# Kernel optimization log

Measured on AMD Instinct MI355X. Metric: run time of the kernel, lower is better.

## Reference

```python
"""Hybrid bidirectional encoder layer (Hymba-style parallel head groups) applied to two request batches with shared weights.

Per layer (pre-RMSNorm, plain residual adds):
  x = x + 0.5 * SwiGLU_1(rmsnorm(x))                      # macaron first half-step FFN
  h = rmsnorm(x); p = h @ w_in                              # ONE combined input projection
  p -> [A: q(8 heads) k,v(2 kv heads)] [B: q,k,v (8 heads)]
  A: windowed GQA (+-128 tokens) with learned per-head sink logit, banded blocks
  B: LongNet dilated attention, branches (w,d) = (128,1),(512,4),(2048,16), keys gathered by stride,
     branches merged per position/head weighted by their softmax denominators
  x = x + w_out @ concat(rmsnorm(A), rmsnorm(B))            # ONE output projection
  x = x + 0.5 * SwiGLU_2(rmsnorm(x))                      # macaron second half-step FFN
final rmsnorm.
Inputs: x_prompt (BATCH, SEQ, D_MODEL), x_sample (DEC_BATCH, DEC_SEQ, D_MODEL), weights.
Outputs: (y_prompt (BATCH, SEQ, D_MODEL), y_sample (DEC_BATCH, DEC_SEQ, D_MODEL)).
"""
import jax, jax.numpy as jnp
from jax import lax

D_MODEL = 1024
BATCH = 16
SEQ = 4096
DEPTH = 1
DEC_BATCH = 8
DEC_SEQ = 4096

HEAD_DIM = 64
N_MIX_HEADS = D_MODEL // HEAD_DIM
A_Q_HEADS = N_MIX_HEADS // 2
A_KV_HEADS = 2
A_GROUP = A_Q_HEADS // A_KV_HEADS
A_HALF_WINDOW = 128
A_BLOCK = 128
B_HEADS = N_MIX_HEADS - A_Q_HEADS
B_PAIRS = ((128, 1), (512, 4), (2048, 16))
B_BLOCK = 64
A_WIDTH = A_Q_HEADS * HEAD_DIM
A_KV_WIDTH = A_KV_HEADS * HEAD_DIM
B_WIDTH = B_HEADS * HEAD_DIM
IN_WIDTH = A_WIDTH + 2 * A_KV_WIDTH + 3 * B_WIDTH
MIX_WIDTH = A_WIDTH + B_WIDTH
D_FF = ((8 * D_MODEL // 3 + 255) // 256) * 256
ROPE_THETA = 500000.0
ROPE_DIM = HEAD_DIM // 4
NORM_EPS = 1e-6
NEG_INF = -1e30


def rmsnorm(x, g):
    xf = x.astype(jnp.float32)
    y = xf * lax.rsqrt(jnp.mean(xf * xf, axis=-1, keepdims=True) + NORM_EPS) * g.astype(jnp.float32)
    return y.astype(x.dtype)


def swiglu(x, w_gate, w_up, w_down):
    return (jax.nn.silu(x @ w_gate) * (x @ w_up)) @ w_down


def partial_rotary(x, pos):
    half = ROPE_DIM // 2
    inv = jnp.power(jnp.float32(ROPE_THETA), -jnp.arange(half, dtype=jnp.float32) * (2.0 / ROPE_DIM))
    ang = pos.astype(jnp.float32)[:, None] * inv[None, :]
    cos = jnp.cos(ang)[None, :, None, :]
    sin = jnp.sin(ang)[None, :, None, :]
    xf = x.astype(jnp.float32)
    x1, x2, rest = xf[..., :half], xf[..., half:ROPE_DIM], xf[..., ROPE_DIM:]
    out = jnp.concatenate([x1 * cos - x2 * sin, x2 * cos + x1 * sin, rest], axis=-1)
    return out.astype(x.dtype)


def banded_attention(q, k, v, half_window, block, sink=None):
    """Bidirectional sliding-window attention |i-j| <= half_window in banded blocks.
    q: (N, L, Hkv, G, Dh); k, v: (N, L, Hkv, Dh); sink: (Hkv, G) or None.
    Returns o (N, L, Hkv, G, Dh) and log-sum-exp of the scores (N, L, Hkv, G)."""
    n, L, hk, g, dh = q.shape
    nb = -(-L // block)
    Lp = nb * block
    q = jnp.pad(q, ((0, 0), (0, Lp - L), (0, 0), (0, 0), (0, 0)))
    kv_pad = ((0, 0), (block, block + Lp - L), (0, 0), (0, 0))
    k = jnp.pad(k, kv_pad)
    v = jnp.pad(v, kv_pad)
    qb = q.reshape(n, nb, block, hk, g, dh)

    def windows(t):
        return jnp.concatenate(
            [t[:, i * block:i * block + Lp].reshape(n, nb, block, hk, dh) for i in range(3)], axis=2)

    kb, vb = windows(k), windows(v)
    qpos = jnp.arange(nb)[:, None] * block + jnp.arange(block)[None, :]
    kpos = (jnp.arange(nb)[:, None] - 1) * block + jnp.arange(3 * block)[None, :]
    mask = (jnp.abs(kpos[:, None, :] - qpos[:, :, None]) <= half_window) & \
        ((kpos >= 0) & (kpos < L))[:, None, :]
    s = jnp.einsum('nbqhgd,nbkhd->nbhgqk', qb, kb, preferred_element_type=jnp.float32) * (dh ** -0.5)
    s = jnp.where(mask[None, :, None, None], s, NEG_INF)
    m = jnp.max(s, axis=-1)
    if sink is not None:
        sink_f = sink.astype(jnp.float32)[:, :, None]
        m = jnp.maximum(m, sink_f)
    e = jnp.exp(s - m[..., None])
    denom = jnp.sum(e, axis=-1)
    if sink is not None:
        denom = denom + jnp.exp(sink_f - m)
    p = (e / denom[..., None]).astype(v.dtype)
    o = jnp.einsum('nbhgqk,nbkhd->nbqhgd', p, vb).reshape(n, Lp, hk, g, dh)[:, :L]
    lse = (m + jnp.log(denom)).transpose(0, 1, 4, 2, 3).reshape(n, Lp, hk, g)[:, :L]
    return o, lse


def dilated_attention(q, k, v):
    """LongNet mixture of dilations, bidirectional. q, k, v: (N, S, H, Dh) -> (N, S, H, Dh)."""
    n, S, h, dh = q.shape
    outs, lses = [], []
    for window, d in B_PAIRS:
        hw = window // (2 * d)
        L = S // d

        def to_sub(t):
            return t.reshape(n, L, d, h, dh).transpose(0, 2, 1, 3, 4).reshape(n * d, L, h, dh)

        o, lse = banded_attention(to_sub(q)[:, :, :, None], to_sub(k), to_sub(v), hw, B_BLOCK)
        outs.append(o[:, :, :, 0].reshape(n, d, L, h, dh).transpose(0, 2, 1, 3, 4).reshape(n, S, h, dh))
        lses.append(lse[..., 0].reshape(n, d, L, h).transpose(0, 2, 1, 3).reshape(n, S, h))
    alpha = jax.nn.softmax(jnp.stack(lses, axis=0), axis=0)
    return jnp.einsum('gnsh,gnshd->nshd', alpha.astype(q.dtype), jnp.stack(outs, axis=0))


def token_mixer(h, w_in, a_sink, a_out_norm, b_out_norm, w_out):
    n, S, _ = h.shape
    pos = jnp.arange(S)
    proj = h @ w_in
    cuts = [A_WIDTH, A_WIDTH + A_KV_WIDTH, A_WIDTH + 2 * A_KV_WIDTH,
            A_WIDTH + 2 * A_KV_WIDTH + B_WIDTH, A_WIDTH + 2 * A_KV_WIDTH + 2 * B_WIDTH]
    aq, ak, av, bq, bk, bv = jnp.split(proj, cuts, axis=-1)
    aq = partial_rotary(aq.reshape(n, S, A_Q_HEADS, HEAD_DIM), pos).reshape(n, S, A_KV_HEADS, A_GROUP, HEAD_DIM)
    ak = partial_rotary(ak.reshape(n, S, A_KV_HEADS, HEAD_DIM), pos)
    av = av.reshape(n, S, A_KV_HEADS, HEAD_DIM)
    oa, _ = banded_attention(aq, ak, av, A_HALF_WINDOW, A_BLOCK, sink=a_sink)
    oa = oa.reshape(n, S, A_WIDTH)
    bq = partial_rotary(bq.reshape(n, S, B_HEADS, HEAD_DIM), pos)
    bk = partial_rotary(bk.reshape(n, S, B_HEADS, HEAD_DIM), pos)
    bv = bv.reshape(n, S, B_HEADS, HEAD_DIM)
    ob = dilated_attention(bq, bk, bv).reshape(n, S, B_WIDTH)
    merged = jnp.concatenate([rmsnorm(oa, a_out_norm), rmsnorm(ob, b_out_norm)], axis=-1)
    return merged @ w_out


def trunk(x, ffn1_norm, ffn1_w_gate, ffn1_w_up, ffn1_w_down, mix_norm, w_in, a_sink,
          a_out_norm, b_out_norm, w_out, ffn2_norm, ffn2_w_gate, ffn2_w_up, ffn2_w_down, final_norm):
    for l in range(DEPTH):
        x = x + 0.5 * swiglu(rmsnorm(x, ffn1_norm[l]), ffn1_w_gate[l], ffn1_w_up[l], ffn1_w_down[l])
        x = x + token_mixer(rmsnorm(x, mix_norm[l]), w_in[l], a_sink[l], a_out_norm[l], b_out_norm[l], w_out[l])
        x = x + 0.5 * swiglu(rmsnorm(x, ffn2_norm[l]), ffn2_w_gate[l], ffn2_w_up[l], ffn2_w_down[l])
    return rmsnorm(x, final_norm)


def setup_inputs(seed: int = 0) -> dict:
    key = jax.random.key(seed)
    ks = jax.random.split(key, 20)
    f32 = jnp.float32

    def w(k, shape, fan_in):
        return jax.random.normal(k, shape, f32) * (fan_in ** -0.5)

    def gain(k, shape):
        return 1.0 + 0.02 * jax.random.normal(k, shape, f32)

    return {
        'x_prompt': jax.random.normal(ks[0], (BATCH, SEQ, D_MODEL), f32),
        'x_sample': jax.random.normal(ks[1], (DEC_BATCH, DEC_SEQ, D_MODEL), f32),
        'ffn1_norm': gain(ks[2], (DEPTH, D_MODEL)),
        'ffn1_w_gate': w(ks[3], (DEPTH, D_MODEL, D_FF), D_MODEL),
        'ffn1_w_up': w(ks[4], (DEPTH, D_MODEL, D_FF), D_MODEL),
        'ffn1_w_down': w(ks[5], (DEPTH, D_FF, D_MODEL), D_FF),
        'mix_norm': gain(ks[6], (DEPTH, D_MODEL)),
        'w_in': w(ks[7], (DEPTH, D_MODEL, IN_WIDTH), D_MODEL),
        'a_sink': jax.random.normal(ks[8], (DEPTH, A_KV_HEADS, A_GROUP), f32),
        'a_out_norm': gain(ks[9], (DEPTH, A_WIDTH)),
        'b_out_norm': gain(ks[10], (DEPTH, B_WIDTH)),
        'w_out': w(ks[11], (DEPTH, MIX_WIDTH, D_MODEL), MIX_WIDTH),
        'ffn2_norm': gain(ks[12], (DEPTH, D_MODEL)),
        'ffn2_w_gate': w(ks[13], (DEPTH, D_MODEL, D_FF), D_MODEL),
        'ffn2_w_up': w(ks[14], (DEPTH, D_MODEL, D_FF), D_MODEL),
        'ffn2_w_down': w(ks[15], (DEPTH, D_FF, D_MODEL), D_FF),
        'final_norm': gain(ks[16], (D_MODEL,)),
    }


def reference(x_prompt, x_sample, ffn1_norm, ffn1_w_gate, ffn1_w_up, ffn1_w_down, mix_norm, w_in,
              a_sink, a_out_norm, b_out_norm, w_out, ffn2_norm, ffn2_w_gate, ffn2_w_up, ffn2_w_down,
              final_norm):
    y_prompt = trunk(x_prompt, ffn1_norm, ffn1_w_gate, ffn1_w_up, ffn1_w_down, mix_norm, w_in, a_sink,
                     a_out_norm, b_out_norm, w_out, ffn2_norm, ffn2_w_gate, ffn2_w_up, ffn2_w_down, final_norm)
    y_sample = trunk(x_sample, ffn1_norm, ffn1_w_gate, ffn1_w_up, ffn1_w_down, mix_norm, w_in, a_sink,
                     a_out_norm, b_out_norm, w_out, ffn2_norm, ffn2_w_gate, ffn2_w_up, ffn2_w_down, final_norm)
    return (y_prompt, y_sample)
```

## Files before the change

### kernel.hip

```cpp
#include <hip/hip_runtime.h>
#include <hip/hip_cooperative_groups.h>
#include <cstdio>
#include <cstdint>
namespace cg = cooperative_groups;
namespace pg8 {
#define PG8_LAS __attribute__((address_space(3)))
typedef unsigned short bf16_t;
typedef short bf16x8 __attribute__((ext_vector_type(8)));
typedef float f32x4 __attribute__((ext_vector_type(4)));
typedef unsigned u32x4 __attribute__((ext_vector_type(4)));
constexpr int BM = 256, BK = 64, HALF = 128, HTB = HALF * BK * 2  , STAGE_BYTES = 8 * HTB, NXCD = 8, WGM = 8;

__host__ __device__ __forceinline__ int lds_byte(int r, int c) { const int st = (r >> 4) * 2 + (c >> 5), rr = r & 15, cc = c & 31, ob = rr * 64 + cc * 2; return st * 1024 + (ob ^ (((ob >> 9) & 1) << 5)); }
__host__ __device__ __forceinline__ void stage_rc(int b, int& R, int& C) { const int st = b / 1024, sb = b % 1024, swz = sb ^ (((sb >> 9) & 1) << 5); R = (st >> 1) * 16 + swz / 64; C = (st & 1) * 32 + (swz % 64) / 2; }
__host__ __device__ __forceinline__ int perm32(int rho) { const int n = rho >> 4, i = rho & 15; return 8 * (i >> 2) + 4 * n + (i & 3); }

struct Unit { int pm, pn; };
struct Gemm { const bf16_t* A; const bf16_t* Bt; int M, N, K; };

struct StaticOrder {
    int nM, nN, nwg, G, c;
    __host__ __device__ void init(int M, int N, int G_, int c_) { nM = M / BM; nN = N / BM; nwg = nM * nN; G = G_; c = c_; }
    __host__ __device__ bool next(int i, Unit& u) const {
        const long L = (long)i * G + c; if (L >= nwg) return false;
        int wgid = (int)L; { const int q = nwg / NXCD, r = nwg % NXCD, xcd = wgid % NXCD, off = wgid / NXCD; wgid = (xcd < r ? xcd * (q + 1) : r * (q + 1) + (xcd - r) * q) + off; }
        const int nig = WGM * nN, gid = wgid / nig, fm = gid * WGM, gsz = (nM - fm) < WGM ? (nM - fm) : WGM;
        u.pm = fm + ((wgid % nig) % gsz); u.pn = (wgid % nig) / gsz; return true;
    }
    __device__ __forceinline__ void a_ready(const Unit&) const {}
    __device__ __forceinline__ void done(const Unit&) const {}
};
__device__ __forceinline__ unsigned cvt_pk_bf16(float lo, float hi) { unsigned r; asm volatile("v_cvt_pk_bf16_f32 %0, %1, %2" : "=v"(r) : "v"(lo), "v"(hi)); return r; }

__device__ __forceinline__ float silu_f(float x) { return x * __builtin_amdgcn_rcpf(1.0f + __builtin_amdgcn_exp2f(-1.4426950408889634f * x)); }
__device__ __forceinline__ float rstd_of(float ss) { return __builtin_amdgcn_rsqf(ss * (1.0f / 1024.0f) + 1e-6f); }

struct EpiGateUp {
    static constexpr bool PERM = true, AFTER_DRAIN = false;
    bf16_t* H; const float* ss;
    __device__ __forceinline__ void operator()(const f32x4 (&acc)[2][2][4][2], const Unit& u, int wr, int wc, int fr, int fq) const {
        const int row0 = u.pm * BM + wr * 64 + fr, hcol = u.pn * 128 + wc * 32 + fq * 8;
#pragma unroll
        for (int ai = 0; ai < 2; ++ai)
#pragma unroll
            for (int m = 0; m < 4; ++m) {
                const int row = row0 + ai * HALF + m * 16; const float rs = rstd_of(ss[row]);
                const f32x4 g0 = acc[ai][0][m][0] * rs, g1 = acc[ai][1][m][0] * rs, u0 = acc[ai][0][m][1] * rs, u1 = acc[ai][1][m][1] * rs;
                u32x4 w;
                w.x = cvt_pk_bf16(silu_f(g0[0]) * u0[0], silu_f(g0[1]) * u0[1]); w.y = cvt_pk_bf16(silu_f(g0[2]) * u0[2], silu_f(g0[3]) * u0[3]);
                w.z = cvt_pk_bf16(silu_f(g1[0]) * u1[0], silu_f(g1[1]) * u1[1]); w.w = cvt_pk_bf16(silu_f(g1[2]) * u1[2], silu_f(g1[3]) * u1[3]);
                *(u32x4*)(H + (size_t)row * 2816 + hcol) = w;
                asm volatile("" ::: "memory");
            }
    }
};

struct EpiResid {
    static constexpr bool PERM = true, AFTER_DRAIN = false;
    const float* res_lo; const float* res_hi; int split;
    float* out; bf16_t* xb; float* ssout; float alpha;
    __device__ __forceinline__ void operator()(const f32x4 (&acc)[2][2][4][2], const Unit& u, int wr, int wc, int fr, int fq) const {
        const int row0 = u.pm * BM + wr * 64 + fr, col0 = u.pn * BM + wc * 32 + fq * 8;
        const float* rbase = (u.pm * BM < split) ? res_lo : res_hi - (size_t)split * 1024;
#pragma unroll
        for (int ai = 0; ai < 2; ++ai)
#pragma unroll
            for (int m = 0; m < 4; ++m) {
                const int row = row0 + ai * HALF + m * 16; float s = 0.f;
#pragma unroll
                for (int bj = 0; bj < 2; ++bj) {
                    const size_t off = (size_t)row * 1024 + col0 + bj * HALF;
                    const f32x4 r0 = *(const f32x4*)(rbase + off), r1 = *(const f32x4*)(rbase + off + 4);
                    const f32x4 v0 = r0 + alpha * acc[ai][bj][m][0], v1 = r1 + alpha * acc[ai][bj][m][1];
                    *(f32x4*)(out + off) = v0; *(f32x4*)(out + off + 4) = v1;
                    if (xb) { u32x4 w; w.x = cvt_pk_bf16(v0[0], v0[1]); w.y = cvt_pk_bf16(v0[2], v0[3]); w.z = cvt_pk_bf16(v1[0], v1[1]); w.w = cvt_pk_bf16(v1[2], v1[3]); *(u32x4*)(xb + off) = w; }
                    s += (v0[0] * v0[0] + v0[1] * v0[1]) + (v0[2] * v0[2] + v0[3] * v0[3]) + (v1[0] * v1[0] + v1[1] * v1[1]) + (v1[2] * v1[2] + v1[3] * v1[3]);
                }
                s += __shfl_xor(s, 16); s += __shfl_xor(s, 32);
                if (fq == 0) atomicAdd(ssout + row, s);
                asm volatile("" ::: "memory");
            }
    }
};

struct EpiQkv {
    static constexpr bool PERM = true, AFTER_DRAIN = false;
    bf16_t* P; const float* ss; const float* rope;
    __device__ __forceinline__ void operator()(const f32x4 (&acc)[2][2][4][2], const Unit& u, int wr, int wc, int fr, int fq) const {
        const int row0 = u.pm * BM + wr * 64 + fr, col0 = u.pn * BM + wc * 32 + fq * 8; const int pn = u.pn;
        const bool isq = (pn <= 1) || (pn == 3) || (pn == 4);
        const float qs = isq ? 0.125f * 1.4426950408889634f : 1.0f;
#pragma unroll
        for (int ai = 0; ai < 2; ++ai)
#pragma unroll
            for (int m = 0; m < 4; ++m) {
                const int row = row0 + ai * HALF + m * 16; const float rs = rstd_of(ss[row]) * qs;
                const float* rp = rope + (size_t)(row & 4095) * 16;
#pragma unroll
                for (int bj = 0; bj < 2; ++bj) {
                    f32x4 v0 = acc[ai][bj][m][0] * rs, v1 = acc[ai][bj][m][1] * rs;
                    const bool rot = ((pn <= 6) && !(pn == 2 && bj == 1)) && ((wc & 1) == 0);
                    if (rot) {
                        const float sg = fq == 0 ? -1.0f : 1.0f; const bool act = fq < 2;
                        { f32x4 o0;
#pragma unroll
                          for (int j = 0; j < 4; ++j) o0[j] = __shfl_xor(v0[j], 16);
                          if (act) { const f32x4 c0 = *(const f32x4*)(rp), s0 = *(const f32x4*)(rp + 8); v0 = v0 * c0 + sg * (o0 * s0); } }
                        { f32x4 o1;
#pragma unroll
                          for (int j = 0; j < 4; ++j) o1[j] = __shfl_xor(v1[j], 16);
                          if (act) { const f32x4 c1 = *(const f32x4*)(rp + 4), s1 = *(const f32x4*)(rp + 12); v1 = v1 * c1 + sg * (o1 * s1); } }
                    }
                    u32x4 w; w.x = cvt_pk_bf16(v0[0], v0[1]); w.y = cvt_pk_bf16(v0[2], v0[3]); w.z = cvt_pk_bf16(v1[0], v1[1]); w.w = cvt_pk_bf16(v1[2], v1[3]);
                    *(u32x4*)(P + (size_t)row * 2304 + col0 + bj * HALF) = w;
                    asm volatile("" ::: "memory");
                }
            }
    }
};
template <class Epi, class Sched, bool ALIGN_EPI = false, bool SP2 = false>
__device__ __forceinline__ void gemm_phase(PG8_LAS unsigned char* lds, const Gemm g, const Sched& S, const Epi& E, const int tid) {
    const int  wid = __builtin_amdgcn_readfirstlane(tid >> 6), lane = tid & 63, wr = wid >> 2, wc = wid & 3, fr = lane & 15, fq = lane >> 4;
    const int K = g.K, nt = K / BK;
    unsigned voffA[2], voffB[2];
#pragma unroll
    for (int i = 0; i < 2; ++i) { int R, C; stage_rc(tid * 16 + i * 8192, R, C); const int Rb = Epi::PERM ? ((R & ~31) + perm32(R & 31)) : R;
        voffA[i] = (unsigned)(R * K + C) * 2u; voffB[i] = (unsigned)(Rb * K + C) * 2u; }
    const size_t kstep = (size_t)(BK * 2);
    const size_t hstep = (size_t)HALF * K * 2;
    const size_t tstep = 2 * hstep;
    const unsigned ldsw = (unsigned)wid * 1024u;
    const int aoff = lds_byte(wr * 64 + fr, fq * 8), boff = lds_byte(wc * 32 + fr, fq * 8);
#define PG8_SA(b, h) (((b) * 2 + (h)) * HTB)
#define PG8_SB(b, h) ((4 + (b) * 2 + (h)) * HTB)
#define PG8_STAGE(bufoff, gbase, voff) do { _Pragma("unroll") for (int _i = 0; _i < 2; ++_i) \
        __builtin_amdgcn_global_load_lds((const unsigned*)((const char*)(gbase) + (voff)[_i]), (PG8_LAS unsigned*)(lds + (bufoff) + ldsw + _i * 8192), 16, 0, 0); } while (0)
#define PG8_LDA(dst, b, h) do { _Pragma("unroll") for (int m = 0; m < 4; ++m) _Pragma("unroll") for (int k = 0; k < 2; ++k) dst[m][k] = *(const PG8_LAS bf16x8*)(lds + PG8_SA(b, h) + aoff + m * 2048 + k * 1024); } while (0)
#define PG8_LDB(dst, b, h) do { _Pragma("unroll") for (int n = 0; n < 2; ++n) _Pragma("unroll") for (int k = 0; k < 2; ++k) dst[n][k] = *(const PG8_LAS bf16x8*)(lds + PG8_SB(b, h) + boff + n * 2048 + k * 1024); } while (0)
#define PG8_MMA(ai, bj, At, Bt) do { __builtin_amdgcn_s_setprio(1); _Pragma("unroll") for (int m = 0; m < 4; ++m) _Pragma("unroll") for (int n = 0; n < 2; ++n) _Pragma("unroll") for (int k = 0; k < 2; ++k) \
        acc[ai][bj][m][n] = __builtin_amdgcn_mfma_f32_16x16x32_bf16(Bt[n][k], At[m][k], acc[ai][bj][m][n], 0, 0, 0); __builtin_amdgcn_s_setprio(0); } while (0)
#define PG8_WAIT_V(n) asm volatile("s_waitcnt vmcnt(" #n ")" ::: "memory")
#define PG8_WAIT_L(n) asm volatile("s_waitcnt lgkmcnt(" #n ")" ::: "memory")
#define PG8_BAR __builtin_amdgcn_s_barrier()
#define PG8_SCHED __builtin_amdgcn_sched_barrier(0)
    Unit cur, nxt; int ui = 0;
    if (!S.next(0, cur)) return;
    f32x4 acc[2][2][4][2];
#pragma unroll
    for (int a = 0; a < 2; ++a)
#pragma unroll
        for (int b = 0; b < 2; ++b)
#pragma unroll
            for (int m = 0; m < 4; ++m)
#pragma unroll
                for (int n = 0; n < 2; ++n) acc[a][b][m][n] = (f32x4){0.f, 0.f, 0.f, 0.f};
    bf16x8 At[4][2], B0[2][2], B1[2][2];
    const char* cA = (const char*)g.A + (size_t)cur.pm * tstep; const char* cB = (const char*)g.Bt + (size_t)cur.pn * tstep;
    S.a_ready(cur);
    if constexpr (SP2) {
        PG8_STAGE(PG8_SB(0, 0), cB, voffB); PG8_STAGE(PG8_SB(0, 1), cB + hstep, voffB); PG8_STAGE(PG8_SA(0, 0), cA, voffA); PG8_STAGE(PG8_SA(0, 1), cA + hstep, voffA);
        if (wr == 1) PG8_BAR;
        PG8_WAIT_V(2); PG8_BAR;
        PG8_STAGE(PG8_SB(1, 0), cB + kstep, voffB); PG8_STAGE(PG8_SA(1, 0), cA + kstep, voffA); PG8_STAGE(PG8_SB(1, 1), cB + hstep + kstep, voffB);
        PG8_WAIT_V(6); PG8_BAR;
    } else {
        PG8_STAGE(PG8_SB(0, 0), cB, voffB); PG8_STAGE(PG8_SA(0, 0), cA, voffA); PG8_STAGE(PG8_SB(0, 1), cB + hstep, voffB); PG8_STAGE(PG8_SA(0, 1), cA + hstep, voffA);
        if (wr == 1) PG8_BAR;
        PG8_WAIT_V(4); PG8_BAR;
        PG8_STAGE(PG8_SB(1, 0), cB + kstep, voffB); PG8_STAGE(PG8_SA(1, 0), cA + kstep, voffA); PG8_STAGE(PG8_SB(1, 1), cB + hstep + kstep, voffB);
        PG8_WAIT_V(6); PG8_BAR;
    }
    for (;;) {
        const bool has_next = S.next(ui + 1, nxt);
        const char* nA = has_next ? (const char*)g.A + (size_t)nxt.pm * tstep : cA; const char* nB = has_next ? (const char*)g.Bt + (size_t)nxt.pn * tstep : cB;
        for (int t = 0; t < nt; t += 2) {
            const bool last = (t == nt - 2);
            const char* a1 = cA + (size_t)(t + 1) * kstep;
            const char* a2 = last ? nA : cA + (size_t)(t + 2) * kstep; const char* b2 = last ? nB : cB + (size_t)(t + 2) * kstep;
            const char* a3 = a2 + kstep; const char* b3 = b2 + kstep;
            if (last && has_next) S.a_ready(nxt);
            if constexpr (SP2) {
            PG8_LDB(B0, 0, 0); PG8_LDB(B1, 0, 1); PG8_SCHED; PG8_LDA(At, 0, 0); PG8_STAGE(PG8_SA(1, 1), a1 + hstep, voffA);
            PG8_WAIT_V(8); PG8_WAIT_L(0); PG8_BAR; PG8_MMA(0, 0, At, B0); PG8_MMA(0, 1, At, B1); PG8_BAR; PG8_SCHED;
            PG8_LDA(At, 0, 1); PG8_STAGE(PG8_SB(0, 0), b2, voffB); PG8_STAGE(PG8_SB(0, 1), b2 + hstep, voffB); PG8_STAGE(PG8_SA(0, 0), a2, voffA);
            PG8_WAIT_V(8); PG8_WAIT_L(0); PG8_BAR; PG8_MMA(1, 0, At, B0); PG8_MMA(1, 1, At, B1); PG8_BAR; PG8_SCHED;
            PG8_LDB(B0, 1, 0); PG8_LDB(B1, 1, 1); PG8_SCHED; PG8_LDA(At, 1, 0); PG8_STAGE(PG8_SA(0, 1), a2 + hstep, voffA);
            PG8_WAIT_V(8); PG8_WAIT_L(0); PG8_BAR; PG8_MMA(0, 0, At, B0); PG8_MMA(0, 1, At, B1); PG8_BAR; PG8_SCHED;
            PG8_LDA(At, 1, 1); PG8_STAGE(PG8_SB(1, 0), b3, voffB); PG8_STAGE(PG8_SB(1, 1), b3 + hstep, voffB); PG8_STAGE(PG8_SA(1, 0), a3, voffA);
            PG8_WAIT_V(8); PG8_WAIT_L(0); PG8_BAR; PG8_MMA(1, 0, At, B0); PG8_MMA(1, 1, At, B1); PG8_BAR; PG8_SCHED;
            } else {
            PG8_LDB(B0, 0, 0); PG8_SCHED; PG8_LDA(At, 0, 0); PG8_STAGE(PG8_SA(1, 1), a1 + hstep, voffA);
            PG8_WAIT_L(8); PG8_BAR; PG8_WAIT_L(0); PG8_MMA(0, 0, At, B0); PG8_BAR; PG8_SCHED;
            PG8_LDB(B1, 0, 1); PG8_STAGE(PG8_SB(0, 0), b2, voffB);
            PG8_BAR; PG8_WAIT_L(0); PG8_MMA(0, 1, At, B1); PG8_BAR;
            PG8_LDA(At, 0, 1); PG8_STAGE(PG8_SA(0, 0), a2, voffA);
            PG8_BAR; PG8_WAIT_L(0); PG8_MMA(1, 0, At, B0); PG8_BAR; PG8_SCHED;
            PG8_STAGE(PG8_SB(0, 1), b2 + hstep, voffB);
            PG8_WAIT_V(6); PG8_BAR; PG8_MMA(1, 1, At, B1); PG8_BAR;
            PG8_LDB(B0, 1, 0); PG8_SCHED; PG8_LDA(At, 1, 0); PG8_STAGE(PG8_SA(0, 1), a2 + hstep, voffA);
            PG8_WAIT_L(8); PG8_BAR; PG8_WAIT_L(0); PG8_MMA(0, 0, At, B0); PG8_BAR; PG8_SCHED;
            PG8_LDB(B1, 1, 1); PG8_STAGE(PG8_SB(1, 0), b3, voffB);
            PG8_BAR; PG8_WAIT_L(0); PG8_MMA(0, 1, At, B1); PG8_BAR;
            PG8_LDA(At, 1, 1); PG8_STAGE(PG8_SA(1, 0), a3, voffA);
            PG8_BAR; PG8_WAIT_L(0); PG8_MMA(1, 0, At, B0); PG8_BAR; PG8_SCHED;
            PG8_STAGE(PG8_SB(1, 1), b3 + hstep, voffB);
            PG8_WAIT_V(6); PG8_BAR; PG8_MMA(1, 1, At, B1); PG8_BAR;
            }
        }
        if constexpr (ALIGN_EPI) { if (wr == 0) PG8_BAR; }
        if constexpr (!Epi::AFTER_DRAIN) { E(acc, cur, wr, wc, fr, fq); S.done(cur); }
        if (!has_next) break;
#pragma unroll
        for (int a = 0; a < 2; ++a)
#pragma unroll
            for (int b = 0; b < 2; ++b)
#pragma unroll
                for (int m = 0; m < 4; ++m)
#pragma unroll
                    for (int n = 0; n < 2; ++n) acc[a][b][m][n] = (f32x4){0.f, 0.f, 0.f, 0.f};
        cur = nxt; cA = nA; cB = nB; ++ui;
        if constexpr (ALIGN_EPI) { if (wr == 1) PG8_BAR; }
    }
    PG8_WAIT_V(0);
    if constexpr (!ALIGN_EPI) { if (wr == 0) PG8_BAR; }
    PG8_BAR;
    if constexpr (Epi::AFTER_DRAIN) { E.fused(acc, cur, wr, wc, fr, fq, lds, wid, lane); S.done(cur); }
#undef PG8_SA
#undef PG8_SB
#undef PG8_STAGE
#undef PG8_LDA
#undef PG8_LDB
#undef PG8_MMA
#undef PG8_WAIT_V
#undef PG8_WAIT_L
#undef PG8_BAR
#undef PG8_SCHED
}
}

namespace mk {
using pg8::bf16_t;
typedef short bf16x8 __attribute__((ext_vector_type(8)));
typedef short s16x4 __attribute__((ext_vector_type(4)));
typedef float f32x16 __attribute__((ext_vector_type(16)));
typedef float f32x4 __attribute__((ext_vector_type(4)));
typedef unsigned u32x4 __attribute__((ext_vector_type(4)));
#define MK_LAS __attribute__((address_space(3)))
constexpr int T = 98304, TP = 65536, D = 1024, FF = 2816, INW = 2304, SEQ = 4096;
constexpr int LDS_BYTES = 131072;
constexpr float INV0 = 1.000000000e+00f, INV1 = 1.939227447e-01f, INV2 = 3.760603093e-02f, INV3 = 7.292664737e-03f, INV4 = 1.414213562e-03f, INV5 = 2.742481757e-04f, INV6 = 5.318295897e-05f, INV7 = 1.031338538e-05f;
constexpr size_t OFF_BIG = 0;
constexpr size_t OFF_MERGED = (size_t)T * FF * 2;
constexpr size_t OFF_XB = OFF_MERGED + (size_t)T * D * 2;
constexpr size_t OFF_LSE = OFF_XB + (size_t)T * D * 2;
constexpr size_t OFF_W = OFF_LSE + (size_t)3 * T * 8 * 4;
constexpr size_t SZ_GU = (size_t)2 * FF * D * 2, SZ_DN = (size_t)D * FF * 2, SZ_IN = (size_t)INW * D * 2, SZ_OUT = (size_t)D * D * 2;
constexpr size_t OFF_GU1 = OFF_W, OFF_DN1 = OFF_GU1 + SZ_GU, OFF_GU2 = OFF_DN1 + SZ_DN, OFF_DN2 = OFF_GU2 + SZ_GU, OFF_WIN = OFF_DN2 + SZ_DN, OFF_WOUT = OFF_WIN + SZ_IN;
constexpr size_t OFF_SS = OFF_WOUT + SZ_OUT;
constexpr size_t OFF_ROPE = OFF_SS + (size_t)4 * T * 4;
constexpr size_t WS_END = OFF_ROPE + (size_t)SEQ * 16 * 4;

struct Args { const float* in[17]; float* out; unsigned char* ws; int ph_lo, ph_hi; };

__device__ __forceinline__ unsigned pk2(float lo, float hi) { return pg8::cvt_pk_bf16(lo, hi); }
__device__ __forceinline__ float wave_sum(float v) {
#pragma unroll
    for (int o = 1; o < 64; o <<= 1) v += __shfl_xor(v, o);
    return v;
}
#define MK_LDS_WAIT() asm volatile("s_waitcnt lgkmcnt(0)" ::: "memory")

__device__ __forceinline__ void p0_weight_item(const float* W0, const float* W1, int kind, int K, int Nsrc, const float* gain0, const float* gain1, bf16_t* WT, MK_LAS float* scr, int item, int nblk, int lane) {
    const int kb = item / nblk, nb = item % nblk, k0 = 64 * kb, n0 = 32 * nb;
    const int R = n0 + (lane & 31);
    const float* src; int col;
    if (kind == 0) { const int n = (R >> 2) & 1; col = 128 * (R >> 8) + 32 * ((R >> 5) & 3) + 8 * ((R >> 3) & 3) + 4 * ((R >> 7) & 1) + (R & 3); src = n ? W1 : W0; }
    else { col = R; src = W0; }
#pragma unroll 8
    for (int i = 0; i < 32; ++i) { const int kk = 2 * i + (lane >> 5); const int k = k0 + kk;
        float g = 1.0f; if (gain0) g = (gain1 && k >= 512) ? gain1[k - 512] : gain0[k];
        scr[kk * 33 + (lane & 31)] = src[(size_t)k * Nsrc + col] * g; }
    MK_LDS_WAIT();
    const int c = lane & 7;
#pragma unroll
    for (int j = 0; j < 4; ++j) { const int n = (lane >> 3) + 8 * j; const MK_LAS float* s = scr + (8 * c) * 33 + n;
        u32x4 o; o.x = pk2(s[0 * 33], s[1 * 33]); o.y = pk2(s[2 * 33], s[3 * 33]); o.z = pk2(s[4 * 33], s[5 * 33]); o.w = pk2(s[6 * 33], s[7 * 33]);
        *(u32x4*)(WT + (size_t)(n0 + n) * K + k0 + 8 * c) = o; }
    MK_LDS_WAIT();
}

__device__ __forceinline__ void phase_prologue(const Args& a, MK_LAS unsigned char* lds, int gw, int NGW, int wave, int lane) {
    MK_LAS float* scr = (MK_LAS float*)(lds + wave * 8448);
    unsigned char* ws = a.ws;
    constexpr int I_GU = (D / 64) * (2 * FF / 32), I_DN = (FF / 64) * (D / 32), I_IN = (D / 64) * (INW / 32), I_OUT = (D / 64) * (D / 32);
    constexpr int NITEMS = 2 * I_GU + 2 * I_DN + I_IN + I_OUT;
    for (int it = gw; it < NITEMS; it += NGW) {
        int r = it; const float *W0, *W1 = nullptr, *g0 = nullptr, *g1 = nullptr; int kind = 1, K = D, Nsrc = D; size_t woff;
        if (r < 2 * I_GU) { const bool s2 = r >= I_GU; r -= s2 ? I_GU : 0; W0 = a.in[s2 ? 13 : 3]; W1 = a.in[s2 ? 14 : 4]; g0 = a.in[s2 ? 12 : 2]; kind = 0; Nsrc = FF; woff = s2 ? OFF_GU2 : OFF_GU1; }
        else if (r < 2 * I_GU + 2 * I_DN) { r -= 2 * I_GU; const bool s2 = r >= I_DN; r -= s2 ? I_DN : 0; W0 = a.in[s2 ? 15 : 5]; K = FF; woff = s2 ? OFF_DN2 : OFF_DN1; }
        else if (r < 2 * I_GU + 2 * I_DN + I_IN) { r -= 2 * I_GU + 2 * I_DN; W0 = a.in[7]; g0 = a.in[6]; Nsrc = INW; woff = OFF_WIN; }
        else { r -= 2 * I_GU + 2 * I_DN + I_IN; W0 = a.in[11]; g0 = a.in[9]; g1 = a.in[10]; woff = OFF_WOUT; }
        const int nblk = (kind == 0 ? 2 * FF : Nsrc) / 32;
        p0_weight_item(W0, W1, kind, K, Nsrc, g0, g1, (bf16_t*)(ws + woff), scr, r, nblk, lane);
    }
    bf16_t* xb = (bf16_t*)(ws + OFF_XB); float* ss = (float*)(ws + OFF_SS);
    for (int row = gw; row < T; row += NGW) {
        const float* xr = row < TP ? a.in[0] + (size_t)row * D : a.in[1] + (size_t)(row - TP) * D;
        float s = 0.f;
#pragma unroll
        for (int j = 0; j < 2; ++j) {
            const f32x4 v0 = *(const f32x4*)(xr + j * 512 + lane * 8), v1 = *(const f32x4*)(xr + j * 512 + lane * 8 + 4);
            s += (v0[0] * v0[0] + v0[1] * v0[1]) + (v0[2] * v0[2] + v0[3] * v0[3]) + (v1[0] * v1[0] + v1[1] * v1[1]) + (v1[2] * v1[2] + v1[3] * v1[3]);
            u32x4 w; w.x = pk2(v0[0], v0[1]); w.y = pk2(v0[2], v0[3]); w.z = pk2(v1[0], v1[1]); w.w = pk2(v1[2], v1[3]);
            *(u32x4*)(xb + (size_t)row * D + j * 512 + lane * 8) = w;
        }
        s = wave_sum(s);
        if (lane == 0) { ss[row] = s; ss[T + row] = 0.f; ss[2 * T + row] = 0.f; ss[3 * T + row] = 0.f; }
    }
    float* rope = (float*)(ws + OFF_ROPE);
    for (int i = gw * 64 + lane; i < SEQ * 8; i += NGW * 64) {
        const int pos = i >> 3, j = i & 7;
        const float inv = j == 0 ? INV0 : j == 1 ? INV1 : j == 2 ? INV2 : j == 3 ? INV3 : j == 4 ? INV4 : j == 5 ? INV5 : j == 6 ? INV6 : INV7;
        const float ang = (float)pos * inv;
        double tr = (double)ang * 0.15915494309189535; tr -= __builtin_floor(tr);
        const float fr = (float)tr;
        rope[pos * 16 + j] = __builtin_amdgcn_cosf(fr); rope[pos * 16 + 8 + j] = __builtin_amdgcn_sinf(fr);
    }
}

__device__ __forceinline__ int crow(int r, int hi) { return (r & 3) + 8 * (r >> 2) + 4 * hi; }
typedef short v4i16_t __attribute__((ext_vector_type(4)));
__device__ __forceinline__ s16x4 vtr(const MK_LAS unsigned char* p) { return __builtin_bit_cast(s16x4, __builtin_amdgcn_ds_read_tr16_b64_v4i16((MK_LAS v4i16_t*)p)); }
#define MK_MFMA32(a, b, c) __builtin_amdgcn_mfma_f32_32x32x16_bf16(a, b, c, 0, 0, 0)

struct TileDesc {
    size_t rowbase;
    int qcol, kcol, vcol;
    int stride, res, t0, hw, L;
    bf16_t* out; int out_ld, out_col;
    float* lse;
    float sink_l2; int has_sink;
};
constexpr float ATT_THR = 8.0f;

__device__ __forceinline__ void attn_tile(const bf16_t* __restrict__ proj, const TileDesc& d, MK_LAS unsigned char* wl, int lane) {
    const int r32 = lane & 31, hi = lane >> 5;
    MK_LAS float* wsf = (MK_LAS float*)(wl + 4096);
    const int nkt = d.hw / 16 + 1;
    const int kt_lo = d.t0 >= d.hw ? 0 : ((d.hw - d.t0) >> 5);
    int kt_hi = (d.L - d.t0 + d.hw) >> 5; kt_hi = kt_hi < nkt ? kt_hi : nkt;
    const size_t tokstride = (size_t)d.stride * INW;
    const bf16_t* seq0 = proj + (d.rowbase + d.res) * INW;
    const bf16_t* qp = seq0 + (size_t)(d.t0 + r32) * tokstride + d.qcol + hi * 8;
    bf16x8 qr[4];
#pragma unroll
    for (int d0 = 0; d0 < 4; ++d0) qr[d0] = *(const bf16x8*)(qp + d0 * 16);
    const bf16_t* kbase = seq0 + d.kcol + hi * 8 + (size_t)r32 * tokstride;
    const bf16_t* vbase = seq0 + d.vcol + (lane & 7) * 8 + (size_t)(lane >> 3) * tokstride;
    const int vwoff = ((lane & 7) >> 2) * 2048 + (lane >> 3) * 64 + (lane & 3) * 16;
    const int vrbase = ((lane >> 4) & 1) * 32 + (lane & 3) * 8 + (4 * hi + ((lane & 15) >> 2)) * 64;
    float mhat = -1.0e4f, lsum = 0.f;
    f32x16 o0 = {}, o1 = {};
    bf16x8 kn[4]; u32x4 vn[4];
    {
        const size_t so = (size_t)(d.t0 - d.hw + 32 * kt_lo) * tokstride;
#pragma unroll
        for (int d0 = 0; d0 < 4; ++d0) kn[d0] = *(const bf16x8*)(kbase + so + d0 * 16);
#pragma unroll
        for (int i = 0; i < 4; ++i) vn[i] = *(const u32x4*)(vbase + so + (size_t)(i * 8) * tokstride);
    }
    for (int kt = kt_lo; kt < kt_hi; ++kt) {
        bf16x8 kf[4]; u32x4 vv[4];
#pragma unroll
        for (int i = 0; i < 4; ++i) { kf[i] = kn[i]; vv[i] = vn[i]; }
        if (kt + 1 < kt_hi) {
            const size_t so = (size_t)(d.t0 - d.hw + 32 * (kt + 1)) * tokstride;
#pragma unroll
            for (int d0 = 0; d0 < 4; ++d0) kn[d0] = *(const bf16x8*)(kbase + so + d0 * 16);
#pragma unroll
            for (int i = 0; i < 4; ++i) vn[i] = *(const u32x4*)(vbase + so + (size_t)(i * 8) * tokstride);
        }
        f32x16 p = {};
#pragma unroll
        for (int d0 = 0; d0 < 4; ++d0) p = MK_MFMA32(kf[d0], qr[d0], p);
#pragma unroll
        for (int i = 0; i < 4; ++i) *(MK_LAS u32x4*)(wl + vwoff + i * 512) = vv[i];
        if (kt == 0) {
#pragma unroll
            for (int r = 0; r < 16; ++r) if (crow(r, hi) < r32) p[r] = -1.0e30f;
        }
        if (kt == nkt - 1) {
#pragma unroll
            for (int r = 0; r < 16; ++r) if (crow(r, hi) > r32) p[r] = -1.0e30f;
        }
        float rm = __builtin_fmaxf(p[0], p[1]);
#pragma unroll
        for (int r = 2; r < 16; ++r) rm = __builtin_fmaxf(rm, p[r]);
        rm = __builtin_fmaxf(rm, __shfl_xor(rm, 32));
        if (__any(rm > mhat + ATT_THR)) {
            const float mnew = __builtin_fmaxf(mhat, rm), f = __builtin_amdgcn_exp2f(mhat - mnew);
            lsum *= f; mhat = mnew;
            if (hi == 0) wsf[r32] = f;
            MK_LDS_WAIT();
#pragma unroll
            for (int g = 0; g < 4; ++g) { const f32x4 w4 = *(const MK_LAS f32x4*)(wsf + 8 * g + 4 * hi);
#pragma unroll
                for (int j = 0; j < 4; ++j) { o0[4 * g + j] *= w4[j]; o1[4 * g + j] *= w4[j]; } }
        }
        float sacc = 0.f;
#pragma unroll
        for (int r = 0; r < 16; ++r) { p[r] = __builtin_amdgcn_exp2f(p[r] - mhat); sacc += p[r]; }
        lsum += sacc;
        u32x4 pw0, pw1;
        pw0.x = pk2(p[0], p[1]); pw0.y = pk2(p[2], p[3]); pw0.z = pk2(p[4], p[5]); pw0.w = pk2(p[6], p[7]);
        pw1.x = pk2(p[8], p[9]); pw1.y = pk2(p[10], p[11]); pw1.z = pk2(p[12], p[13]); pw1.w = pk2(p[14], p[15]);
        MK_LDS_WAIT();
        const MK_LAS unsigned char* vp = wl + vrbase;
#define MK_VFR(off) __builtin_shufflevector(vtr(vp + (off)), vtr(vp + (off) + 512), 0, 1, 2, 3, 4, 5, 6, 7)
        const bf16x8 v00 = MK_VFR(0), v01 = MK_VFR(2048), v10 = MK_VFR(1024), v11 = MK_VFR(2048 + 1024);
#undef MK_VFR
        o0 = MK_MFMA32(__builtin_bit_cast(bf16x8, pw0), v00, o0); o1 = MK_MFMA32(__builtin_bit_cast(bf16x8, pw0), v01, o1);
        o0 = MK_MFMA32(__builtin_bit_cast(bf16x8, pw1), v10, o0); o1 = MK_MFMA32(__builtin_bit_cast(bf16x8, pw1), v11, o1);
    }
    float ltot = lsum + __shfl_xor(lsum, 32);
    if (d.has_sink) ltot += __builtin_amdgcn_exp2f(d.sink_l2 - mhat);
    const float rl = 1.0f / ltot;
    if (hi == 0) wsf[r32] = rl;
    MK_LDS_WAIT();
    MK_LAS bf16_t* stg = (MK_LAS bf16_t*)wl;
#pragma unroll
    for (int g = 0; g < 4; ++g) { const f32x4 w4 = *(const MK_LAS f32x4*)(wsf + 8 * g + 4 * hi);
#pragma unroll
        for (int j = 0; j < 4; ++j) { const int r = 4 * g + j, orow = crow(r, hi);
            stg[orow * 64 + r32] = (bf16_t)(pk2(o0[r] * w4[j], 0.f) & 0xffffu); stg[orow * 64 + 32 + r32] = (bf16_t)(pk2(o1[r] * w4[j], 0.f) & 0xffffu); } }
    MK_LDS_WAIT();
#pragma unroll
    for (int i = 0; i < 4; ++i) { const int row = i * 8 + (lane >> 3), ch = lane & 7;
        *(u32x4*)(d.out + (d.rowbase + d.res + (size_t)d.stride * (d.t0 + row)) * d.out_ld + d.out_col + ch * 8) = *(const MK_LAS u32x4*)(stg + row * 64 + ch * 8); }
    if (d.lse && hi == 0) d.lse[(d.rowbase + d.res + (size_t)d.stride * (d.t0 + r32)) * 8] = mhat + __builtin_log2f(ltot);
    MK_LDS_WAIT();
}

__device__ __forceinline__ void phase_attention(const Args& a, MK_LAS unsigned char* lds, int gw, int NGW, int wave, int lane) {
    MK_LAS unsigned char* wl = lds + wave * 4352;
    unsigned char* ws = a.ws;
    const bf16_t* proj = (const bf16_t*)(ws + OFF_BIG);
    bf16_t* merged = (bf16_t*)(ws + OFF_MERGED); bf16_t* ob23 = (bf16_t*)(ws + OFF_XB); float* lse = (float*)(ws + OFF_LSE);
    constexpr int NA = 24 * 8 * 128, NB = 3 * NA;
    for (int it = gw; it < NA + NB; it += NGW) {
        TileDesc d;
        if (it < NA) {
            const int ts = it & 127, hq = (it >> 7) & 7, n = it >> 10;
            d.rowbase = (size_t)n * SEQ; d.qcol = hq * 64; d.kcol = 512 + (hq >> 2) * 64; d.vcol = 640 + (hq >> 2) * 64;
            d.stride = 1; d.res = 0; d.t0 = ts * 32; d.hw = 128; d.L = SEQ;
            d.out = merged; d.out_ld = 1024; d.out_col = hq * 64; d.lse = nullptr;
            d.sink_l2 = a.in[8][hq] * 1.4426950408889634f; d.has_sink = 1;
        } else {
            const int ib = it - NA; const int g = ib / NA, rem = ib - g * NA;
            const int f = rem & 127, h = (rem >> 7) & 7, n = rem >> 10;
            const int sh = 2 * g, dd = 1 << sh;
            d.rowbase = (size_t)n * SEQ; d.qcol = 768 + h * 64; d.kcol = 1280 + h * 64; d.vcol = 1792 + h * 64;
            d.stride = dd; d.res = f & (dd - 1); d.t0 = (f >> sh) * 32; d.hw = 64; d.L = SEQ >> sh;
            if (g == 0) { d.out = merged; d.out_ld = 1024; d.out_col = 512 + h * 64; }
            else { d.out = ob23 + (size_t)(g - 1) * T * 512; d.out_ld = 512; d.out_col = h * 64; }
            d.lse = lse + (size_t)g * T * 8 + h; d.sink_l2 = 0.f; d.has_sink = 0;
        }
        attn_tile(proj, d, wl, lane);
    }
}

__device__ __forceinline__ void unpack8(const u32x4 w, float (&v)[8]) {
    v[0] = __uint_as_float(w.x << 16); v[1] = __uint_as_float(w.x & 0xffff0000u); v[2] = __uint_as_float(w.y << 16); v[3] = __uint_as_float(w.y & 0xffff0000u);
    v[4] = __uint_as_float(w.z << 16); v[5] = __uint_as_float(w.z & 0xffff0000u); v[6] = __uint_as_float(w.w << 16); v[7] = __uint_as_float(w.w & 0xffff0000u);
}
__device__ __forceinline__ u32x4 pack8(const float (&v)[8], float s) { u32x4 w; w.x = pk2(v[0] * s, v[1] * s); w.y = pk2(v[2] * s, v[3] * s); w.z = pk2(v[4] * s, v[5] * s); w.w = pk2(v[6] * s, v[7] * s); return w; }
__device__ __forceinline__ void phase_finalize(const Args& a, int gw, int NGW, int lane) {
    unsigned char* ws = a.ws;
    bf16_t* merged = (bf16_t*)(ws + OFF_MERGED); const bf16_t* ob2 = (const bf16_t*)(ws + OFF_XB); const bf16_t* ob3 = ob2 + (size_t)T * 512; const float* lse = (const float*)(ws + OFF_LSE);
    const int h = lane >> 3;
    for (int row = gw; row < T; row += NGW) {
        bf16_t* mr = merged + (size_t)row * 1024;
        float va[8], b1[8], b2[8], b3[8];
        unpack8(*(const u32x4*)(mr + lane * 8), va);
        unpack8(*(const u32x4*)(mr + 512 + lane * 8), b1);
        unpack8(*(const u32x4*)(ob2 + (size_t)row * 512 + lane * 8), b2);
        unpack8(*(const u32x4*)(ob3 + (size_t)row * 512 + lane * 8), b3);
        const float l1 = lse[(size_t)row * 8 + h], l2 = lse[(size_t)T * 8 + (size_t)row * 8 + h], l3 = lse[(size_t)2 * T * 8 + (size_t)row * 8 + h];
        const float mx = __builtin_fmaxf(l1, __builtin_fmaxf(l2, l3));
        const float e1 = __builtin_amdgcn_exp2f(l1 - mx), e2 = __builtin_amdgcn_exp2f(l2 - mx), e3 = __builtin_amdgcn_exp2f(l3 - mx), ri = 1.0f / (e1 + e2 + e3);
        const float w1 = e1 * ri, w2 = e2 * ri, w3 = e3 * ri;
        float sa = 0.f, sb = 0.f;
#pragma unroll
        for (int j = 0; j < 8; ++j) { b1[j] = w1 * b1[j] + w2 * b2[j] + w3 * b3[j]; sa += va[j] * va[j]; sb += b1[j] * b1[j]; }
        sa = wave_sum(sa); sb = wave_sum(sb);
        const float ra = __builtin_amdgcn_rsqf(sa * (1.0f / 512.0f) + 1e-6f), rb = __builtin_amdgcn_rsqf(sb * (1.0f / 512.0f) + 1e-6f);
        *(u32x4*)(mr + lane * 8) = pack8(va, ra);
        *(u32x4*)(mr + 512 + lane * 8) = pack8(b1, rb);
    }
}

__device__ __forceinline__ void phase_final_norm(const Args& a, int gw, int NGW, int lane) {
    const float* ss = (const float*)(a.ws + OFF_SS) + (size_t)3 * T; const float* gain = a.in[16];
    f32x4 g[4];
#pragma unroll
    for (int j = 0; j < 4; ++j) g[j] = *(const f32x4*)(gain + j * 256 + lane * 4);
    for (int row = gw; row < T; row += NGW) {
        float* xr = a.out + (size_t)row * D; const float rs = pg8::rstd_of(ss[row]);
#pragma unroll
        for (int j = 0; j < 4; ++j) { f32x4 v = *(const f32x4*)(xr + j * 256 + lane * 4); v = v * rs * g[j]; *(f32x4*)(xr + j * 256 + lane * 4) = v; }
    }
}

constexpr int NPHASE = 10;
#ifndef MK_MASK
#define MK_MASK 0x3ff
#endif
#define MK_ON(p) ((MK_MASK >> (p)) & 1)
__global__ __launch_bounds__(512) void mk_fwd(const Args a) {
    extern __shared__ __attribute__((aligned(16))) unsigned char lds_raw[];
    MK_LAS unsigned char* lds = (MK_LAS unsigned char*)lds_raw;
    cg::grid_group grid = cg::this_grid();
    for (int ph = a.ph_lo; ph < a.ph_hi; ++ph) {
        int tid = threadIdx.x; asm volatile("" : "+v"(tid));
        const int lane = tid & 63, wave = __builtin_amdgcn_readfirstlane(tid >> 6);
        int G = gridDim.x, bid = blockIdx.x; asm volatile("" : "+s"(G), "+s"(bid));
        const int vcu = (bid & 7) * (G >> 3) + (bid >> 3);
        const int gw = vcu * 8 + wave, NGW = G * 8;
        unsigned char* ws = a.ws; asm volatile("" : "+s"(ws));
        float* ss = (float*)(ws + OFF_SS);
        if (MK_ON(0) && ph == 0) phase_prologue(a, lds, gw, NGW, wave, lane);
        else if (MK_ON(1) && (ph == 1 || ph == 7)) {
            const bool second = ph == 7;
            pg8::Gemm g; g.A = (const bf16_t*)(ws + OFF_XB); g.Bt = (const bf16_t*)(ws + (second ? OFF_GU2 : OFF_GU1)); g.M = T; g.N = 2 * FF; g.K = D;
            pg8::StaticOrder S; S.init(T, 2 * FF, G, bid);
            pg8::EpiGateUp E; E.H = (bf16_t*)(ws + OFF_BIG); E.ss = ss + (second ? 2 * (size_t)T : 0);
            pg8::gemm_phase<pg8::EpiGateUp, pg8::StaticOrder, true, true>(lds, g, S, E, tid);
        } else if (MK_ON(2) && (ph == 2 || ph == 6 || ph == 8)) {
            pg8::Gemm g; pg8::EpiResid E; E.out = a.out; E.split = TP;
            if (ph == 2) { g.A = (const bf16_t*)(ws + OFF_BIG); g.Bt = (const bf16_t*)(ws + OFF_DN1); g.K = FF; E.res_lo = a.in[0]; E.res_hi = a.in[1]; E.xb = (bf16_t*)(ws + OFF_XB); E.ssout = ss + T; E.alpha = 0.5f; }
            else if (ph == 6) { g.A = (const bf16_t*)(ws + OFF_MERGED); g.Bt = (const bf16_t*)(ws + OFF_WOUT); g.K = D; E.res_lo = a.out; E.res_hi = a.out + (size_t)TP * D; E.xb = (bf16_t*)(ws + OFF_XB); E.ssout = ss + 2 * (size_t)T; E.alpha = 1.0f; }
            else { g.A = (const bf16_t*)(ws + OFF_BIG); g.Bt = (const bf16_t*)(ws + OFF_DN2); g.K = FF; E.res_lo = a.out; E.res_hi = a.out + (size_t)TP * D; E.xb = nullptr; E.ssout = ss + 3 * (size_t)T; E.alpha = 0.5f; }
            g.M = T; g.N = D;
            pg8::StaticOrder S; S.init(T, D, G, bid);
            pg8::gemm_phase<pg8::EpiResid, pg8::StaticOrder, true, true>(lds, g, S, E, tid);
        } else if (MK_ON(3) && ph == 3) {
            pg8::Gemm g; g.A = (const bf16_t*)(ws + OFF_XB); g.Bt = (const bf16_t*)(ws + OFF_WIN); g.M = T; g.N = INW; g.K = D;
            pg8::StaticOrder S; S.init(T, INW, G, bid);
            pg8::EpiQkv E; E.P = (bf16_t*)(ws + OFF_BIG); E.ss = ss + T; E.rope = (const float*)(ws + OFF_ROPE);
            pg8::gemm_phase<pg8::EpiQkv, pg8::StaticOrder, true, true>(lds, g, S, E, tid);
        } else if (MK_ON(4) && ph == 4) phase_attention(a, lds, gw, NGW, wave, lane);
        else if (MK_ON(5) && ph == 5) phase_finalize(a, gw, NGW, lane);
        else if (MK_ON(9) && ph == 9) phase_final_norm(a, gw, NGW, lane);
        if (ph + 1 < a.ph_hi) grid.sync();
    }
}
}

#ifndef MK_N_LAUNCHES
#define MK_N_LAUNCHES 1
#endif
extern "C" void kernel_launch(void* const* d_in, const int* in_sizes, int n_in, void* d_out, int out_size, void* d_ws, size_t ws_size, hipStream_t stream) {
    static int grid = 0;
    if (grid == 0) {
        if (n_in != 17 || out_size != mk::T * mk::D || ws_size < mk::WS_END) { fprintf(stderr, "kernel_launch: unexpected shapes (n_in %d out %d ws %zu need %zu)\n", n_in, out_size, ws_size, (size_t)mk::WS_END); grid = -1; return; }
        int dev = 0, cus = 0, per_cu = 0;
        hipGetDevice(&dev); hipDeviceGetAttribute(&cus, hipDeviceAttributeMultiprocessorCount, dev);
        if (hipFuncSetAttribute((const void*)mk::mk_fwd, hipFuncAttributeMaxDynamicSharedMemorySize, mk::LDS_BYTES) != hipSuccess) { fprintf(stderr, "kernel_launch: hipFuncSetAttribute failed\n"); grid = -1; return; }
        if (hipOccupancyMaxActiveBlocksPerMultiprocessor(&per_cu, (const void*)mk::mk_fwd, 512, mk::LDS_BYTES) != hipSuccess || per_cu < 1) { fprintf(stderr, "kernel_launch: occupancy query says %d\n", per_cu); per_cu = 1; }
        (void)hipGetLastError();
        grid = cus * 1;
        if (grid % 8) grid -= grid % 8;
    }
    if (grid < 0) return;
    mk::Args a{};
    for (int i = 0; i < 17; ++i) a.in[i] = (const float*)d_in[i];
    a.out = (float*)d_out; a.ws = (unsigned char*)d_ws;
#if MK_N_LAUNCHES == 1
    a.ph_lo = 0; a.ph_hi = 10;
    void* args[] = {(void*)&a};
    hipError_t e = hipLaunchCooperativeKernel((const void*)mk::mk_fwd, dim3(grid), dim3(512), args, mk::LDS_BYTES, stream);
    if (e != hipSuccess) fprintf(stderr, "kernel_launch: cooperative launch failed: %s (grid %d)\n", hipGetErrorString(e), grid);
#else
    for (int p = 0; p < 10; ++p) { a.ph_lo = p; a.ph_hi = p + 1; hipLaunchKernelGGL(mk::mk_fwd, dim3(grid), dim3(512), mk::LDS_BYTES, stream, a); }
#endif
}
```

Baseline: 5.305 ms.

## Stage attention K/V per workgroup in LDS and batch row loads in elementwise phases

The attention phase now gives each workgroup a whole item: a query block with its banded or dilated key range. K and V for that range are prefetched into registers and stored into a shared LDS tile, double-buffered across items, so all 8 waves read them from LDS instead of each wave loading its own K/V from global memory. The prologue, finalize and final-norm row loops now issue loads for 4 rows before computing, and the residual epilogue preloads all of its residual reads before the math, all to raise memory-level parallelism. LDS grows slightly, the weight-prep loop is fully unrolled, and a debug MK_REP phase-repeat path is added (off by default). The cost is more registers and extra barriers per attention item.

```diff
diff --git a/kernel.hip b/kernel.hip
--- a/kernel.hip
+++ b/kernel.hip
@@ -63,23 +63,29 @@
         const int row0 = u.pm * BM + wr * 64 + fr, col0 = u.pn * BM + wc * 32 + fq * 8;
         const float* rbase = (u.pm * BM < split) ? res_lo : res_hi - (size_t)split * 1024;
 #pragma unroll
-        for (int ai = 0; ai < 2; ++ai)
+        for (int ai = 0; ai < 2; ++ai) {
+            f32x4 rr[4][2][2];
+#pragma unroll
+            for (int m = 0; m < 4; ++m)
+#pragma unroll
+                for (int bj = 0; bj < 2; ++bj) { const size_t off = (size_t)(row0 + ai * HALF + m * 16) * 1024 + col0 + bj * HALF;
+                    rr[m][bj][0] = *(const f32x4*)(rbase + off); rr[m][bj][1] = *(const f32x4*)(rbase + off + 4); }
 #pragma unroll
             for (int m = 0; m < 4; ++m) {
                 const int row = row0 + ai * HALF + m * 16; float s = 0.f;
 #pragma unroll
                 for (int bj = 0; bj < 2; ++bj) {
                     const size_t off = (size_t)row * 1024 + col0 + bj * HALF;
-                    const f32x4 r0 = *(const f32x4*)(rbase + off), r1 = *(const f32x4*)(rbase + off + 4);
-                    const f32x4 v0 = r0 + alpha * acc[ai][bj][m][0], v1 = r1 + alpha * acc[ai][bj][m][1];
+                    const f32x4 v0 = rr[m][bj][0] + alpha * acc[ai][bj][m][0], v1 = rr[m][bj][1] + alpha * acc[ai][bj][m][1];
                     *(f32x4*)(out + off) = v0; *(f32x4*)(out + off + 4) = v1;
                     if (xb) { u32x4 w; w.x = cvt_pk_bf16(v0[0], v0[1]); w.y = cvt_pk_bf16(v0[2], v0[3]); w.z = cvt_pk_bf16(v1[0], v1[1]); w.w = cvt_pk_bf16(v1[2], v1[3]); *(u32x4*)(xb + off) = w; }
                     s += (v0[0] * v0[0] + v0[1] * v0[1]) + (v0[2] * v0[2] + v0[3] * v0[3]) + (v1[0] * v1[0] + v1[1] * v1[1]) + (v1[2] * v1[2] + v1[3] * v1[3]);
                 }
                 s += __shfl_xor(s, 16); s += __shfl_xor(s, 32);
                 if (fq == 0) atomicAdd(ssout + row, s);
-                asm volatile("" ::: "memory");
             }
+            asm volatile("" ::: "memory");
+        }
     }
 };
 
@@ -247,7 +253,7 @@
 typedef unsigned u32x4 __attribute__((ext_vector_type(4)));
 #define MK_LAS __attribute__((address_space(3)))
 constexpr int T = 98304, TP = 65536, D = 1024, FF = 2816, INW = 2304, SEQ = 4096;
-constexpr int LDS_BYTES = 131072;
+constexpr int LDS_BYTES = 133120;
 constexpr float INV0 = 1.000000000e+00f, INV1 = 1.939227447e-01f, INV2 = 3.760603093e-02f, INV3 = 7.292664737e-03f, INV4 = 1.414213562e-03f, INV5 = 2.742481757e-04f, INV6 = 5.318295897e-05f, INV7 = 1.031338538e-05f;
 constexpr size_t OFF_BIG = 0;
 constexpr size_t OFF_MERGED = (size_t)T * FF * 2;
@@ -276,7 +282,7 @@
     const float* src; int col;
     if (kind == 0) { const int n = (R >> 2) & 1; col = 128 * (R >> 8) + 32 * ((R >> 5) & 3) + 8 * ((R >> 3) & 3) + 4 * ((R >> 7) & 1) + (R & 3); src = n ? W1 : W0; }
     else { col = R; src = W0; }
-#pragma unroll 8
+#pragma unroll
     for (int i = 0; i < 32; ++i) { const int kk = 2 * i + (lane >> 5); const int k = k0 + kk;
         float g = 1.0f; if (gain0) g = (gain1 && k >= 512) ? gain1[k - 512] : gain0[k];
         scr[kk * 33 + (lane & 31)] = src[(size_t)k * Nsrc + col] * g; }
@@ -304,18 +310,22 @@
         p0_weight_item(W0, W1, kind, K, Nsrc, g0, g1, (bf16_t*)(ws + woff), scr, r, nblk, lane);
     }
     bf16_t* xb = (bf16_t*)(ws + OFF_XB); float* ss = (float*)(ws + OFF_SS);
-    for (int row = gw; row < T; row += NGW) {
-        const float* xr = row < TP ? a.in[0] + (size_t)row * D : a.in[1] + (size_t)(row - TP) * D;
-        float s = 0.f;
-#pragma unroll
-        for (int j = 0; j < 2; ++j) {
-            const f32x4 v0 = *(const f32x4*)(xr + j * 512 + lane * 8), v1 = *(const f32x4*)(xr + j * 512 + lane * 8 + 4);
-            s += (v0[0] * v0[0] + v0[1] * v0[1]) + (v0[2] * v0[2] + v0[3] * v0[3]) + (v1[0] * v1[0] + v1[1] * v1[1]) + (v1[2] * v1[2] + v1[3] * v1[3]);
-            u32x4 w; w.x = pk2(v0[0], v0[1]); w.y = pk2(v0[2], v0[3]); w.z = pk2(v1[0], v1[1]); w.w = pk2(v1[2], v1[3]);
-            *(u32x4*)(xb + (size_t)row * D + j * 512 + lane * 8) = w;
-        }
-        s = wave_sum(s);
-        if (lane == 0) { ss[row] = s; ss[T + row] = 0.f; ss[2 * T + row] = 0.f; ss[3 * T + row] = 0.f; }
+    constexpr int RB = 4;
+    for (int row0 = gw * RB; row0 < T; row0 += NGW * RB) {
+        f32x4 v[RB][4];
+#pragma unroll
+        for (int q = 0; q < RB; ++q) { const int row = row0 + q; const float* xr = row < TP ? a.in[0] + (size_t)row * D : a.in[1] + (size_t)(row - TP) * D;
+#pragma unroll
+            for (int j = 0; j < 2; ++j) { v[q][2 * j] = *(const f32x4*)(xr + j * 512 + lane * 8); v[q][2 * j + 1] = *(const f32x4*)(xr + j * 512 + lane * 8 + 4); } }
+#pragma unroll
+        for (int q = 0; q < RB; ++q) { const int row = row0 + q; float s = 0.f;
+#pragma unroll
+            for (int j = 0; j < 2; ++j) { const f32x4 v0 = v[q][2 * j], v1 = v[q][2 * j + 1];
+                s += (v0[0] * v0[0] + v0[1] * v0[1]) + (v0[2] * v0[2] + v0[3] * v0[3]) + (v1[0] * v1[0] + v1[1] * v1[1]) + (v1[2] * v1[2] + v1[3] * v1[3]);
+                u32x4 w; w.x = pk2(v0[0], v0[1]); w.y = pk2(v0[2], v0[3]); w.z = pk2(v1[0], v1[1]); w.w = pk2(v1[2], v1[3]);
+                *(u32x4*)(xb + (size_t)row * D + j * 512 + lane * 8) = w; }
+            s = wave_sum(s);
+            if (lane == 0) { ss[row] = s; ss[T + row] = 0.f; ss[2 * T + row] = 0.f; ss[3 * T + row] = 0.f; } }
     }
     float* rope = (float*)(ws + OFF_ROPE);
     for (int i = gw * 64 + lane; i < SEQ * 8; i += NGW * 64) {
@@ -332,59 +342,92 @@
 typedef short v4i16_t __attribute__((ext_vector_type(4)));
 __device__ __forceinline__ s16x4 vtr(const MK_LAS unsigned char* p) { return __builtin_bit_cast(s16x4, __builtin_amdgcn_ds_read_tr16_b64_v4i16((MK_LAS v4i16_t*)p)); }
 #define MK_MFMA32(a, b, c) __builtin_amdgcn_mfma_f32_32x32x16_bf16(a, b, c, 0, 0, 0)
-
-struct TileDesc {
+constexpr int ATT_NK = 384, ATT_KCS = (ATT_NK + 1) * 16  , ATT_VOFF = 49408, ATT_VDS = ATT_NK * 64  , ATT_WOFF = ATT_VOFF + 2 * ATT_VDS, ATT_WSZ = 4224;
+static_assert(8 * ATT_KCS <= ATT_VOFF && ATT_WOFF + 8 * ATT_WSZ <= LDS_BYTES, "attention LDS map");
+constexpr float ATT_THR = 8.0f;
+#define MK_WAIT_BAR() asm volatile("s_waitcnt lgkmcnt(0)\n\ts_barrier" ::: "memory")
+
+struct AttItem {
     size_t rowbase;
     int qcol, kcol, vcol;
-    int stride, res, t0, hw, L;
+    int stride, res, hw, L;
+    int kb0, NK;
+    int q0;
+    int isA;
     bf16_t* out; int out_ld, out_col;
     float* lse;
-    float sink_l2; int has_sink;
 };
-constexpr float ATT_THR = 8.0f;
-
-__device__ __forceinline__ void attn_tile(const bf16_t* __restrict__ proj, const TileDesc& d, MK_LAS unsigned char* wl, int lane) {
+__device__ __forceinline__ void att_decode(const Args& a, int id, AttItem& I) {
+    unsigned char* ws = a.ws;
+    bf16_t* merged = (bf16_t*)(ws + OFF_MERGED);
+    constexpr int NA = 24 * 2 * 64;
+    if (id < NA) {
+        const int n = id >> 7, kvh = (id >> 6) & 1, qb = id & 63;
+        I.rowbase = (size_t)n * SEQ; I.qcol = kvh * 256; I.kcol = 512 + kvh * 64; I.vcol = 640 + kvh * 64;
+        I.stride = 1; I.res = 0; I.hw = 128; I.L = SEQ; I.kb0 = 64 * qb - 128; I.NK = 320; I.q0 = 64 * qb; I.isA = 1;
+        I.out = merged; I.out_ld = 1024; I.out_col = kvh * 256; I.lse = nullptr;
+    } else {
+        const int idb = id - NA; const int n = idb / 384, rem = idb - n * 384, h = rem / 48, k = rem - h * 48, g = k >> 4, f = k & 15;
+        const int sh = 2 * g, dd = 1 << sh, c = f >> sh;
+        I.rowbase = (size_t)n * SEQ; I.qcol = 768 + h * 64; I.kcol = 1280 + h * 64; I.vcol = 1792 + h * 64;
+        I.stride = dd; I.res = f & (dd - 1); I.hw = 64; I.L = SEQ >> sh; I.kb0 = 256 * c - 64; I.NK = 384; I.q0 = 256 * c; I.isA = 0;
+        if (g == 0) { I.out = merged; I.out_ld = 1024; I.out_col = 512 + h * 64; }
+        else { I.out = (bf16_t*)(ws + OFF_XB) + (size_t)(g - 1) * T * 512; I.out_ld = 512; I.out_col = h * 64; }
+        I.lse = (float*)(ws + OFF_LSE) + (size_t)g * T * 8 + h;
+    }
+}
+__device__ __forceinline__ void att_prefetch(const bf16_t* __restrict__ proj, const AttItem& I, int tid, u32x4 (&kr)[6], u32x4 (&vr)[6]) {
+    const bf16_t* seq0 = proj + (I.rowbase + I.res) * INW + (tid & 7) * 8;
+    const size_t tokstride = (size_t)I.stride * INW;
+#pragma unroll
+    for (int i = 0; i < 6; ++i) {
+        const int row = i * 64 + (tid >> 3), key = I.kb0 + row;
+        if (row < I.NK && key >= 0 && key < I.L) { const bf16_t* p = seq0 + (size_t)key * tokstride; kr[i] = *(const u32x4*)(p + I.kcol); vr[i] = *(const u32x4*)(p + I.vcol); }
+        else { kr[i] = (u32x4){0u, 0u, 0u, 0u}; vr[i] = (u32x4){0u, 0u, 0u, 0u}; }
+    }
+}
+__device__ __forceinline__ void att_store(MK_LAS unsigned char* lds, int tid, const u32x4 (&kr)[6], const u32x4 (&vr)[6]) {
+    const int chunk = tid & 7;
+    MK_LAS unsigned char* kp = lds + chunk * ATT_KCS + (tid >> 3) * 16;
+    MK_LAS unsigned char* vp = lds + ATT_VOFF + (chunk >> 2) * ATT_VDS + (tid >> 3) * 64 + (chunk & 3) * 16;
+#pragma unroll
+    for (int i = 0; i < 6; ++i) { *(MK_LAS u32x4*)(kp + i * 64 * 16) = kr[i]; *(MK_LAS u32x4*)(vp + i * 64 * 64) = vr[i]; }
+}
+
+__device__ __forceinline__ void att_compute(const Args& a, const bf16_t* __restrict__ proj, const AttItem& I, MK_LAS unsigned char* lds, int wave, int lane) {
     const int r32 = lane & 31, hi = lane >> 5;
+    MK_LAS unsigned char* wl = lds + ATT_WOFF + wave * ATT_WSZ;
     MK_LAS float* wsf = (MK_LAS float*)(wl + 4096);
-    const int nkt = d.hw / 16 + 1;
-    const int kt_lo = d.t0 >= d.hw ? 0 : ((d.hw - d.t0) >> 5);
-    int kt_hi = (d.L - d.t0 + d.hw) >> 5; kt_hi = kt_hi < nkt ? kt_hi : nkt;
-    const size_t tokstride = (size_t)d.stride * INW;
-    const bf16_t* seq0 = proj + (d.rowbase + d.res) * INW;
-    const bf16_t* qp = seq0 + (size_t)(d.t0 + r32) * tokstride + d.qcol + hi * 8;
+    const int hsel = I.isA ? (wave & 3) : 0;
+    const int t0 = I.q0 + 32 * (I.isA ? (wave >> 2) : wave);
+    const int qcol = I.qcol + hsel * 64, ocol = I.out_col + hsel * 64;
+    const int nkt = I.hw / 16 + 1;
+    const int kt_lo = t0 >= I.hw ? 0 : ((I.hw - t0) >> 5);
+    int kt_hi = (I.L - t0 + I.hw) >> 5; kt_hi = kt_hi < nkt ? kt_hi : nkt;
+    const size_t tokstride = (size_t)I.stride * INW;
+    const bf16_t* seq0 = proj + (I.rowbase + I.res) * INW;
+    const bf16_t* qp = seq0 + (size_t)(t0 + r32) * tokstride + qcol + hi * 8;
     bf16x8 qr[4];
 #pragma unroll
     for (int d0 = 0; d0 < 4; ++d0) qr[d0] = *(const bf16x8*)(qp + d0 * 16);
-    const bf16_t* kbase = seq0 + d.kcol + hi * 8 + (size_t)r32 * tokstride;
-    const bf16_t* vbase = seq0 + d.vcol + (lane & 7) * 8 + (size_t)(lane >> 3) * tokstride;
-    const int vwoff = ((lane & 7) >> 2) * 2048 + (lane >> 3) * 64 + (lane & 3) * 16;
-    const int vrbase = ((lane >> 4) & 1) * 32 + (lane & 3) * 8 + (4 * hi + ((lane & 15) >> 2)) * 64;
+    float sink_l2 = 0.f; if (I.isA) sink_l2 = a.in[8][(I.qcol >> 6) + hsel] * 1.4426950408889634f;
+    const MK_LAS unsigned char* kfb = lds + hi * ATT_KCS + r32 * 16;
+    const MK_LAS unsigned char* vfb = lds + ATT_VOFF + ((lane >> 4) & 1) * 32 + (lane & 3) * 8 + (4 * hi + ((lane & 15) >> 2)) * 64;
     float mhat = -1.0e4f, lsum = 0.f;
     f32x16 o0 = {}, o1 = {};
-    bf16x8 kn[4]; u32x4 vn[4];
-    {
-        const size_t so = (size_t)(d.t0 - d.hw + 32 * kt_lo) * tokstride;
-#pragma unroll
-        for (int d0 = 0; d0 < 4; ++d0) kn[d0] = *(const bf16x8*)(kbase + so + d0 * 16);
-#pragma unroll
-        for (int i = 0; i < 4; ++i) vn[i] = *(const u32x4*)(vbase + so + (size_t)(i * 8) * tokstride);
-    }
     for (int kt = kt_lo; kt < kt_hi; ++kt) {
-        bf16x8 kf[4]; u32x4 vv[4];
-#pragma unroll
-        for (int i = 0; i < 4; ++i) { kf[i] = kn[i]; vv[i] = vn[i]; }
-        if (kt + 1 < kt_hi) {
-            const size_t so = (size_t)(d.t0 - d.hw + 32 * (kt + 1)) * tokstride;
-#pragma unroll
-            for (int d0 = 0; d0 < 4; ++d0) kn[d0] = *(const bf16x8*)(kbase + so + d0 * 16);
-#pragma unroll
-            for (int i = 0; i < 4; ++i) vn[i] = *(const u32x4*)(vbase + so + (size_t)(i * 8) * tokstride);
-        }
+        const int krow0 = t0 - I.hw + 32 * kt - I.kb0;
+        const MK_LAS unsigned char* kp = kfb + krow0 * 16;
+        bf16x8 kf[4];
+#pragma unroll
+        for (int d0 = 0; d0 < 4; ++d0) kf[d0] = *(const MK_LAS bf16x8*)(kp + 2 * d0 * ATT_KCS);
+        const MK_LAS unsigned char* vp = vfb + krow0 * 64;
+#define MK_VFR(off) __builtin_shufflevector(vtr(vp + (off)), vtr(vp + (off) + 512), 0, 1, 2, 3, 4, 5, 6, 7)
+        const bf16x8 v00 = MK_VFR(0), v01 = MK_VFR(ATT_VDS), v10 = MK_VFR(1024), v11 = MK_VFR(ATT_VDS + 1024);
+#undef MK_VFR
         f32x16 p = {};
 #pragma unroll
         for (int d0 = 0; d0 < 4; ++d0) p = MK_MFMA32(kf[d0], qr[d0], p);
-#pragma unroll
-        for (int i = 0; i < 4; ++i) *(MK_LAS u32x4*)(wl + vwoff + i * 512) = vv[i];
         if (kt == 0) {
 #pragma unroll
             for (int r = 0; r < 16; ++r) if (crow(r, hi) < r32) p[r] = -1.0e30f;
@@ -406,6 +449,7 @@
             for (int g = 0; g < 4; ++g) { const f32x4 w4 = *(const MK_LAS f32x4*)(wsf + 8 * g + 4 * hi);
 #pragma unroll
                 for (int j = 0; j < 4; ++j) { o0[4 * g + j] *= w4[j]; o1[4 * g + j] *= w4[j]; } }
+            MK_LDS_WAIT();
         }
         float sacc = 0.f;
 #pragma unroll
@@ -414,16 +458,11 @@
         u32x4 pw0, pw1;
         pw0.x = pk2(p[0], p[1]); pw0.y = pk2(p[2], p[3]); pw0.z = pk2(p[4], p[5]); pw0.w = pk2(p[6], p[7]);
         pw1.x = pk2(p[8], p[9]); pw1.y = pk2(p[10], p[11]); pw1.z = pk2(p[12], p[13]); pw1.w = pk2(p[14], p[15]);
-        MK_LDS_WAIT();
-        const MK_LAS unsigned char* vp = wl + vrbase;
-#define MK_VFR(off) __builtin_shufflevector(vtr(vp + (off)), vtr(vp + (off) + 512), 0, 1, 2, 3, 4, 5, 6, 7)
-        const bf16x8 v00 = MK_VFR(0), v01 = MK_VFR(2048), v10 = MK_VFR(1024), v11 = MK_VFR(2048 + 1024);
-#undef MK_VFR
         o0 = MK_MFMA32(__builtin_bit_cast(bf16x8, pw0), v00, o0); o1 = MK_MFMA32(__builtin_bit_cast(bf16x8, pw0), v01, o1);
         o0 = MK_MFMA32(__builtin_bit_cast(bf16x8, pw1), v10, o0); o1 = MK_MFMA32(__builtin_bit_cast(bf16x8, pw1), v11, o1);
     }
     float ltot = lsum + __shfl_xor(lsum, 32);
-    if (d.has_sink) ltot += __builtin_amdgcn_exp2f(d.sink_l2 - mhat);
+    if (I.isA) ltot += __builtin_amdgcn_exp2f(sink_l2 - mhat);
     const float rl = 1.0f / ltot;
     if (hi == 0) wsf[r32] = rl;
     MK_LDS_WAIT();
@@ -436,36 +475,26 @@
     MK_LDS_WAIT();
 #pragma unroll
     for (int i = 0; i < 4; ++i) { const int row = i * 8 + (lane >> 3), ch = lane & 7;
-        *(u32x4*)(d.out + (d.rowbase + d.res + (size_t)d.stride * (d.t0 + row)) * d.out_ld + d.out_col + ch * 8) = *(const MK_LAS u32x4*)(stg + row * 64 + ch * 8); }
-    if (d.lse && hi == 0) d.lse[(d.rowbase + d.res + (size_t)d.stride * (d.t0 + r32)) * 8] = mhat + __builtin_log2f(ltot);
-    MK_LDS_WAIT();
-}
-
-__device__ __forceinline__ void phase_attention(const Args& a, MK_LAS unsigned char* lds, int gw, int NGW, int wave, int lane) {
-    MK_LAS unsigned char* wl = lds + wave * 4352;
-    unsigned char* ws = a.ws;
-    const bf16_t* proj = (const bf16_t*)(ws + OFF_BIG);
-    bf16_t* merged = (bf16_t*)(ws + OFF_MERGED); bf16_t* ob23 = (bf16_t*)(ws + OFF_XB); float* lse = (float*)(ws + OFF_LSE);
-    constexpr int NA = 24 * 8 * 128, NB = 3 * NA;
-    for (int it = gw; it < NA + NB; it += NGW) {
-        TileDesc d;
-        if (it < NA) {
-            const int ts = it & 127, hq = (it >> 7) & 7, n = it >> 10;
-            d.rowbase = (size_t)n * SEQ; d.qcol = hq * 64; d.kcol = 512 + (hq >> 2) * 64; d.vcol = 640 + (hq >> 2) * 64;
-            d.stride = 1; d.res = 0; d.t0 = ts * 32; d.hw = 128; d.L = SEQ;
-            d.out = merged; d.out_ld = 1024; d.out_col = hq * 64; d.lse = nullptr;
-            d.sink_l2 = a.in[8][hq] * 1.4426950408889634f; d.has_sink = 1;
-        } else {
-            const int ib = it - NA; const int g = ib / NA, rem = ib - g * NA;
-            const int f = rem & 127, h = (rem >> 7) & 7, n = rem >> 10;
-            const int sh = 2 * g, dd = 1 << sh;
-            d.rowbase = (size_t)n * SEQ; d.qcol = 768 + h * 64; d.kcol = 1280 + h * 64; d.vcol = 1792 + h * 64;
-            d.stride = dd; d.res = f & (dd - 1); d.t0 = (f >> sh) * 32; d.hw = 64; d.L = SEQ >> sh;
-            if (g == 0) { d.out = merged; d.out_ld = 1024; d.out_col = 512 + h * 64; }
-            else { d.out = ob23 + (size_t)(g - 1) * T * 512; d.out_ld = 512; d.out_col = h * 64; }
-            d.lse = lse + (size_t)g * T * 8 + h; d.sink_l2 = 0.f; d.has_sink = 0;
-        }
-        attn_tile(proj, d, wl, lane);
+        *(u32x4*)(I.out + (I.rowbase + I.res + (size_t)I.stride * (t0 + row)) * I.out_ld + ocol + ch * 8) = *(const MK_LAS u32x4*)(stg + row * 64 + ch * 8); }
+    if (I.lse && hi == 0) I.lse[(I.rowbase + I.res + (size_t)I.stride * (t0 + r32)) * 8] = mhat + __builtin_log2f(ltot);
+}
+
+__device__ __forceinline__ void phase_attention(const Args& a, MK_LAS unsigned char* lds, int vcu, int G, int tid, int wave, int lane) {
+    const bf16_t* proj = (const bf16_t*)(a.ws + OFF_BIG);
+    constexpr int NITEMS = 24 * 2 * 64 + 24 * 8 * 48;
+    u32x4 kr[6], vr[6];
+    int id = vcu;
+    AttItem I;
+    if (id < NITEMS) { att_decode(a, id, I); att_prefetch(proj, I, tid, kr, vr); }
+    while (id < NITEMS) {
+        att_store(lds, tid, kr, vr);
+        MK_WAIT_BAR();
+        const int nid = id + G;
+        if (nid < NITEMS) { AttItem N; att_decode(a, nid, N); att_prefetch(proj, N, tid, kr, vr); }
+        att_compute(a, proj, I, lds, wave, lane);
+        MK_WAIT_BAR();
+        id = nid;
+        if (id < NITEMS) att_decode(a, id, I);
     }
 }
 
@@ -478,24 +507,28 @@
     unsigned char* ws = a.ws;
     bf16_t* merged = (bf16_t*)(ws + OFF_MERGED); const bf16_t* ob2 = (const bf16_t*)(ws + OFF_XB); const bf16_t* ob3 = ob2 + (size_t)T * 512; const float* lse = (const float*)(ws + OFF_LSE);
     const int h = lane >> 3;
-    for (int row = gw; row < T; row += NGW) {
-        bf16_t* mr = merged + (size_t)row * 1024;
-        float va[8], b1[8], b2[8], b3[8];
-        unpack8(*(const u32x4*)(mr + lane * 8), va);
-        unpack8(*(const u32x4*)(mr + 512 + lane * 8), b1);
-        unpack8(*(const u32x4*)(ob2 + (size_t)row * 512 + lane * 8), b2);
-        unpack8(*(const u32x4*)(ob3 + (size_t)row * 512 + lane * 8), b3);
-        const float l1 = lse[(size_t)row * 8 + h], l2 = lse[(size_t)T * 8 + (size_t)row * 8 + h], l3 = lse[(size_t)2 * T * 8 + (size_t)row * 8 + h];
-        const float mx = __builtin_fmaxf(l1, __builtin_fmaxf(l2, l3));
-        const float e1 = __builtin_amdgcn_exp2f(l1 - mx), e2 = __builtin_amdgcn_exp2f(l2 - mx), e3 = __builtin_amdgcn_exp2f(l3 - mx), ri = 1.0f / (e1 + e2 + e3);
-        const float w1 = e1 * ri, w2 = e2 * ri, w3 = e3 * ri;
-        float sa = 0.f, sb = 0.f;
-#pragma unroll
-        for (int j = 0; j < 8; ++j) { b1[j] = w1 * b1[j] + w2 * b2[j] + w3 * b3[j]; sa += va[j] * va[j]; sb += b1[j] * b1[j]; }
-        sa = wave_sum(sa); sb = wave_sum(sb);
-        const float ra = __builtin_amdgcn_rsqf(sa * (1.0f / 512.0f) + 1e-6f), rb = __builtin_amdgcn_rsqf(sb * (1.0f / 512.0f) + 1e-6f);
-        *(u32x4*)(mr + lane * 8) = pack8(va, ra);
-        *(u32x4*)(mr + 512 + lane * 8) = pack8(b1, rb);
+    constexpr int RB = 4;
+    for (int row0 = gw * RB; row0 < T; row0 += NGW * RB) {
+        u32x4 wa[RB], w1[RB], w2[RB], w3[RB]; float l1[RB], l2[RB], l3[RB];
+#pragma unroll
+        for (int q = 0; q < RB; ++q) { const size_t row = row0 + q; const bf16_t* mr = merged + row * 1024;
+            wa[q] = *(const u32x4*)(mr + lane * 8); w1[q] = *(const u32x4*)(mr + 512 + lane * 8);
+            w2[q] = *(const u32x4*)(ob2 + row * 512 + lane * 8); w3[q] = *(const u32x4*)(ob3 + row * 512 + lane * 8);
+            l1[q] = lse[row * 8 + h]; l2[q] = lse[(size_t)T * 8 + row * 8 + h]; l3[q] = lse[(size_t)2 * T * 8 + row * 8 + h]; }
+#pragma unroll
+        for (int q = 0; q < RB; ++q) { bf16_t* mr = merged + (size_t)(row0 + q) * 1024;
+            float va[8], b1[8], b2[8], b3[8];
+            unpack8(wa[q], va); unpack8(w1[q], b1); unpack8(w2[q], b2); unpack8(w3[q], b3);
+            const float mx = __builtin_fmaxf(l1[q], __builtin_fmaxf(l2[q], l3[q]));
+            const float e1 = __builtin_amdgcn_exp2f(l1[q] - mx), e2 = __builtin_amdgcn_exp2f(l2[q] - mx), e3 = __builtin_amdgcn_exp2f(l3[q] - mx), ri = 1.0f / (e1 + e2 + e3);
+            const float c1 = e1 * ri, c2 = e2 * ri, c3 = e3 * ri;
+            float sa = 0.f, sb = 0.f;
+#pragma unroll
+            for (int j = 0; j < 8; ++j) { b1[j] = c1 * b1[j] + c2 * b2[j] + c3 * b3[j]; sa += va[j] * va[j]; sb += b1[j] * b1[j]; }
+            sa = wave_sum(sa); sb = wave_sum(sb);
+            const float ra = __builtin_amdgcn_rsqf(sa * (1.0f / 512.0f) + 1e-6f), rb = __builtin_amdgcn_rsqf(sb * (1.0f / 512.0f) + 1e-6f);
+            *(u32x4*)(mr + lane * 8) = pack8(va, ra);
+            *(u32x4*)(mr + 512 + lane * 8) = pack8(b1, rb); }
     }
 }
 
@@ -504,10 +537,17 @@
     f32x4 g[4];
 #pragma unroll
     for (int j = 0; j < 4; ++j) g[j] = *(const f32x4*)(gain + j * 256 + lane * 4);
-    for (int row = gw; row < T; row += NGW) {
-        float* xr = a.out + (size_t)row * D; const float rs = pg8::rstd_of(ss[row]);
-#pragma unroll
-        for (int j = 0; j < 4; ++j) { f32x4 v = *(const f32x4*)(xr + j * 256 + lane * 4); v = v * rs * g[j]; *(f32x4*)(xr + j * 256 + lane * 4) = v; }
+    constexpr int RB = 4;
+    for (int row0 = gw * RB; row0 < T; row0 += NGW * RB) {
+        f32x4 v[RB][4]; float rs[RB];
+#pragma unroll
+        for (int q = 0; q < RB; ++q) { const float* xr = a.out + (size_t)(row0 + q) * D; rs[q] = ss[row0 + q];
+#pragma unroll
+            for (int j = 0; j < 4; ++j) v[q][j] = *(const f32x4*)(xr + j * 256 + lane * 4); }
+#pragma unroll
+        for (int q = 0; q < RB; ++q) { float* xr = a.out + (size_t)(row0 + q) * D; const float r = pg8::rstd_of(rs[q]);
+#pragma unroll
+            for (int j = 0; j < 4; ++j) *(f32x4*)(xr + j * 256 + lane * 4) = v[q][j] * r * g[j]; }
     }
 }
 
@@ -520,7 +560,13 @@
     extern __shared__ __attribute__((aligned(16))) unsigned char lds_raw[];
     MK_LAS unsigned char* lds = (MK_LAS unsigned char*)lds_raw;
     cg::grid_group grid = cg::this_grid();
-    for (int ph = a.ph_lo; ph < a.ph_hi; ++ph) {
+#ifndef MK_REP
+#define MK_REP 0
+#endif
+    for (int ph2 = a.ph_lo * 2; ph2 < a.ph_hi * 2; ++ph2) {
+        const int ph = ph2 >> 1;
+        if ((ph2 & 1) && !((MK_REP >> ph) & 1)) continue;
+        if (ph2 > a.ph_lo * 2) grid.sync();
         int tid = threadIdx.x; asm volatile("" : "+v"(tid));
         const int lane = tid & 63, wave = __builtin_amdgcn_readfirstlane(tid >> 6);
         int G = gridDim.x, bid = blockIdx.x; asm volatile("" : "+s"(G), "+s"(bid));
@@ -548,10 +594,9 @@
             pg8::StaticOrder S; S.init(T, INW, G, bid);
             pg8::EpiQkv E; E.P = (bf16_t*)(ws + OFF_BIG); E.ss = ss + T; E.rope = (const float*)(ws + OFF_ROPE);
             pg8::gemm_phase<pg8::EpiQkv, pg8::StaticOrder, true, true>(lds, g, S, E, tid);
-        } else if (MK_ON(4) && ph == 4) phase_attention(a, lds, gw, NGW, wave, lane);
+        } else if (MK_ON(4) && ph == 4) phase_attention(a, lds, vcu, G, tid, wave, lane);
         else if (MK_ON(5) && ph == 5) phase_finalize(a, gw, NGW, lane);
         else if (MK_ON(9) && ph == 9) phase_final_norm(a, gw, NGW, lane);
-        if (ph + 1 < a.ph_hi) grid.sync();
     }
 }
 }
```

Result: faster. 5.098 ms (-3.9%).
